# Kernel tuning notes

Hardware: AMD Instinct MI355X
Metric: run time of the kernel (lower is better)

Reference implementation:

```python
import jax, jax.numpy as jnp
from jax import lax
import numpy as np

D_MODEL = 1024
BATCH = 4
SEQ = 4096
DEPTH = 4
DEC_BATCH = 8
DEC_SEQ = 8192

N_EVEN = (DEPTH + 1) // 2
N_ODD = DEPTH // 2
NORM_EPS = 1e-6
CHUNK = 64
Q_BLOCK = 128

GLA_HEADS = 4
GLA_DK = D_MODEL // 8
GLA_DV = D_MODEL // 4
GLA_LR = 16
GLA_GATE_NORM = 16.0
GLA_K_TOT = GLA_HEADS * GLA_DK
GLA_V_TOT = GLA_HEADS * GLA_DV

POOL_GROUPS = 4
POOL_WINDOWS = (2, 4, 8, 16)
POOL_DG = D_MODEL // 8
POOL_W = POOL_GROUPS * POOL_DG

MLA_HEADS = 8
MLA_NOPE = D_MODEL // 16
MLA_ROPE = D_MODEL // 32
MLA_DV = D_MODEL // 16
MLA_Q_LORA = 3 * D_MODEL // 8
MLA_KV_LORA = D_MODEL // 4
MLA_W = MLA_HEADS * MLA_DV
ROPE_THETA = 10000.0

ML_HEADS = 4
ML_DH = D_MODEL // 8
ML_W = ML_HEADS * ML_DH

E_SPLITS = (GLA_K_TOT, GLA_K_TOT, GLA_V_TOT, GLA_V_TOT, 2 * GLA_LR, POOL_W, POOL_W)
E_COLS = sum(E_SPLITS)
E_OUT = GLA_V_TOT + POOL_W
O_SPLITS = (MLA_Q_LORA, MLA_KV_LORA, MLA_ROPE, MLA_W, ML_W, ML_W, ML_W, ML_W, 4 * ML_HEADS, ML_W)
O_COLS = sum(O_SPLITS)
O_OUT = MLA_W + ML_W


F32 = jnp.float32


def rmsnorm(x, g):
    xf = x.astype(F32)
    y = xf * lax.rsqrt(jnp.mean(xf * xf, axis=-1, keepdims=True) + NORM_EPS) * g.astype(F32)
    return y.astype(x.dtype)


def head_rmsnorm(o, g):
    y = o * lax.rsqrt(jnp.mean(o * o, axis=-1, keepdims=True) + NORM_EPS) * g.astype(F32)
    B, H, S, d = y.shape
    return y.transpose(0, 2, 1, 3).reshape(B, S, H * d)


def split_cols(z, sizes):
    idx = [int(i) for i in np.cumsum(sizes)[:-1]]
    return jnp.split(z, idx, axis=-1)


def to_heads(t, n_heads):
    B, S, _ = t.shape
    return t.reshape(B, S, n_heads, -1).transpose(0, 2, 1, 3)


def flip_seq(t):
    return jnp.flip(t, axis=2)


def chunk_first(t):
    B, H, S = t.shape[:3]
    t = t.reshape(B, H, S // CHUNK, CHUNK, *t.shape[3:])
    return jnp.moveaxis(t, 2, 0)


def chunk_last(t):
    t = jnp.moveaxis(t, 0, 2)
    B, H, N, L = t.shape[:4]
    return t.reshape(B, H, N * L, *t.shape[4:])


def gla_scan(q, k, v, log_a, inclusive):
    B, H, S, dk = q.shape
    dv = v.shape[-1]
    mask = jnp.tril(jnp.ones((CHUNK, CHUNK), bool), 0 if inclusive else -1)

    def step(state, inp):
        qc, kc, vc, ac = inp
        b = jnp.cumsum(ac, axis=-2)
        b_last = b[..., -1:, :]
        qe = qc * jnp.exp(b)
        a = jnp.einsum('bhid,bhjd->bhij', qe, kc * jnp.exp(-b))
        a = jnp.where(mask, a, 0.0)
        o = jnp.einsum('bhij,bhjv->bhiv', a, vc) + jnp.einsum('bhid,bhdv->bhiv', qe, state)
        state = (jnp.exp(b_last)[..., 0, :, None] * state
                 + jnp.einsum('bhjd,bhjv->bhdv', kc * jnp.exp(b_last - b), vc))
        return state, o

    init = jnp.zeros((B, H, dk, dv), F32)
    _, o = lax.scan(step, init, (chunk_first(q), chunk_first(k), chunk_first(v), chunk_first(log_a)))
    return chunk_last(o)


def mlstm_scan(q, k, v, log_i, log_f, inclusive):
    B, H, S, dk = q.shape
    dv = v.shape[-1]
    mask = jnp.tril(jnp.ones((CHUNK, CHUNK), bool), 0 if inclusive else -1)

    def step(carry, inp):
        C, n, m = carry
        qc, kc, vc, li, lf = inp
        b = jnp.cumsum(lf, axis=-1)
        g = b[..., -1]
        d = jnp.where(mask, b[..., :, None] - b[..., None, :] + li[..., None, :], -jnp.inf)
        inter = b + m[..., None]
        m_t = jnp.maximum(inter, jnp.max(d, axis=-1))
        s = jnp.einsum('bhid,bhjd->bhij', qc, kc) * jnp.exp(d - m_t[..., None])
        e = jnp.exp(inter - m_t)
        num = jnp.einsum('bhij,bhjv->bhiv', s, vc) + e[..., None] * jnp.einsum('bhid,bhdv->bhiv', qc, C)
        den = jnp.sum(s, axis=-1) + e * jnp.einsum('bhid,bhd->bhi', qc, n)
        h = num / jnp.maximum(jnp.abs(den), jnp.exp(-m_t))[..., None]
        lw = g[..., None] - b + li
        m_new = jnp.maximum(g + m, jnp.max(lw, axis=-1))
        wk = jnp.exp(lw - m_new[..., None])
        decay = jnp.exp(g + m - m_new)
        C = decay[..., None, None] * C + jnp.einsum('bhj,bhjd,bhjv->bhdv', wk, kc, vc)
        n = decay[..., None] * n + jnp.einsum('bhj,bhjd->bhd', wk, kc)
        return (C, n, m_new), h

    init = (jnp.zeros((B, H, dk, dv), F32), jnp.zeros((B, H, dk), F32), jnp.zeros((B, H), F32))
    _, h = lax.scan(step, init, (chunk_first(q), chunk_first(k), chunk_first(v),
                                 chunk_first(log_i), chunk_first(log_f)))
    return chunk_last(h)


def multiscale_pool(u, pool_w, pool_scale):
    B, S, _ = u.shape
    ug = u.astype(F32).reshape(B, S, POOL_GROUPS, POOL_DG)
    cs = jnp.concatenate([jnp.zeros_like(ug[:, :1]), jnp.cumsum(ug, axis=1)], axis=1)
    pos = jnp.arange(S)
    outs = []
    for gi, w in enumerate(POOL_WINDOWS):
        lo = jnp.clip(pos - w // 2, 0, S)
        hi = jnp.clip(pos + w // 2, 0, S)
        csg = cs[:, :, gi]
        win_sum = jnp.take(csg, hi, axis=1) - jnp.take(csg, lo, axis=1)
        cnt = (hi - lo).astype(F32)[None, :, None]
        outs.append(win_sum / cnt - ug[:, :, gi])
    pooled = jnp.stack(outs, axis=2)
    mixed = jnp.einsum('bsgc,gcd->bsgd', pooled, pool_w.astype(F32)).reshape(B, S, POOL_W)
    return mixed * pool_scale.astype(F32)


def rope_tables(S):
    inv = ROPE_THETA ** (-jnp.arange(0, MLA_ROPE, 2, dtype=F32) / MLA_ROPE)
    ang = jnp.arange(S, dtype=F32)[:, None] * inv[None, :]
    return jnp.cos(ang), jnp.sin(ang)


def apply_rope(x, cos, sin):
    xf = x.astype(F32)
    x1, x2 = jnp.split(xf, 2, axis=-1)
    return jnp.concatenate([x1 * cos - x2 * sin, x2 * cos + x1 * sin], axis=-1).astype(x.dtype)


def mla_attention(q_nope, q_rope, k_nope, k_rope, v):
    B, S, H, _ = q_nope.shape
    scale = (MLA_NOPE + MLA_ROPE) ** -0.5
    nb = S // Q_BLOCK

    def blocks(t):
        return jnp.moveaxis(t.reshape(B, nb, Q_BLOCK, *t.shape[2:]), 1, 0)

    def attend(qs):
        qn, qr = qs
        s = (jnp.einsum('bqhd,bkhd->bhqk', qn, k_nope, preferred_element_type=F32)
             + jnp.einsum('bqhr,bkr->bhqk', qr, k_rope, preferred_element_type=F32)) * scale
        p = jax.nn.softmax(s, axis=-1)
        return jnp.einsum('bhqk,bkhd->bqhd', p.astype(v.dtype), v)

    o = lax.map(attend, (blocks(q_nope), blocks(q_rope)))
    return jnp.moveaxis(o, 0, 1).reshape(B, S, H * MLA_DV)


def even_layer(h, w_in, a_up, a_bias, gla_norm_g, pool_w, pool_scale, w_out):
    B, S, _ = h.shape
    z = h @ w_in
    q, k, v, gla_gate, a_lr, pool_u, pool_gate = split_cols(z, E_SPLITS)
    q = to_heads(q, GLA_HEADS).astype(F32) * GLA_DK ** -0.5
    k = to_heads(k, GLA_HEADS).astype(F32)
    v = to_heads(v, GLA_HEADS).astype(F32)
    lr_f, lr_b = jnp.split(a_lr, 2, axis=-1)
    log_a_f = jax.nn.log_sigmoid((lr_f @ a_up[0] + a_bias[0]).astype(F32)) / GLA_GATE_NORM
    log_a_b = jax.nn.log_sigmoid((lr_b @ a_up[1] + a_bias[1]).astype(F32)) / GLA_GATE_NORM
    log_a_f = to_heads(log_a_f, GLA_HEADS)
    log_a_b = to_heads(log_a_b, GLA_HEADS)
    o = (gla_scan(q, k, v, log_a_f, True)
         + flip_seq(gla_scan(flip_seq(q), flip_seq(k), flip_seq(v), flip_seq(log_a_b), False)))
    gla_out = head_rmsnorm(o, gla_norm_g).astype(h.dtype) * jax.nn.silu(gla_gate)
    pool_out = multiscale_pool(pool_u, pool_w, pool_scale).astype(h.dtype) * jax.nn.silu(pool_gate)
    return jnp.concatenate([gla_out, pool_out], axis=-1) @ w_out


def odd_layer(h, cos, sin, w_in, q_norm_g, q_up, kv_norm_g, kv_up, if_bias, ml_norm_g, w_out):
    B, S, _ = h.shape
    z = h @ w_in
    cq, ckv, k_rope, mla_gate, mq, mk, mv, mo, mif, ml_gate = split_cols(z, O_SPLITS)
    qh = (rmsnorm(cq, q_norm_g) @ q_up).reshape(B, S, MLA_HEADS, MLA_NOPE + MLA_ROPE)
    q_nope, q_rope = qh[..., :MLA_NOPE], qh[..., MLA_NOPE:]
    kvh = (rmsnorm(ckv, kv_norm_g) @ kv_up).reshape(B, S, MLA_HEADS, MLA_NOPE + MLA_DV)
    k_nope, v_mla = kvh[..., :MLA_NOPE], kvh[..., MLA_NOPE:]
    q_rope = apply_rope(q_rope, cos[:, None, :], sin[:, None, :])
    k_rope = apply_rope(k_rope, cos, sin)
    mla_out = mla_attention(q_nope, q_rope, k_nope, k_rope, v_mla) * jax.nn.silu(mla_gate)
    q = to_heads(mq, ML_HEADS).astype(F32)
    k = to_heads(mk, ML_HEADS).astype(F32) * ML_DH ** -0.5
    v = to_heads(mv, ML_HEADS).astype(F32)
    gates = (mif.astype(F32) + if_bias.astype(F32)).reshape(B, S, 4, ML_HEADS).transpose(2, 0, 3, 1)
    li_f, li_b = gates[0], gates[1]
    lf_f, lf_b = jax.nn.log_sigmoid(gates[2]), jax.nn.log_sigmoid(gates[3])
    hm = (mlstm_scan(q, k, v, li_f, lf_f, True)
          + flip_seq(mlstm_scan(flip_seq(q), flip_seq(k), flip_seq(v), flip_seq(li_b), flip_seq(lf_b), False)))
    ml_out = head_rmsnorm(hm, ml_norm_g) * jax.nn.sigmoid(mo.astype(F32))
    ml_out = ml_out.astype(h.dtype) * jax.nn.silu(ml_gate)
    return jnp.concatenate([mla_out.astype(h.dtype), ml_out], axis=-1) @ w_out


def trunk(x, norm_g, final_norm_g, e_w_in, e_gla_a_up, e_gla_a_bias, e_gla_norm_g, e_pool_w,
          e_pool_scale, e_w_out, o_w_in, o_q_norm_g, o_q_up, o_kv_norm_g, o_kv_up, o_if_bias,
          o_mlstm_norm_g, o_w_out):
    S = x.shape[1]
    cos, sin = rope_tables(S)
    for layer in range(DEPTH):
        h = rmsnorm(x, norm_g[layer])
        i = layer // 2
        if layer % 2 == 0:
            y = even_layer(h, e_w_in[i], e_gla_a_up[i], e_gla_a_bias[i], e_gla_norm_g[i],
                           e_pool_w[i], e_pool_scale[i], e_w_out[i])
        else:
            y = odd_layer(h, cos, sin, o_w_in[i], o_q_norm_g[i], o_q_up[i], o_kv_norm_g[i], o_kv_up[i],
                          o_if_bias[i], o_mlstm_norm_g[i], o_w_out[i])
        x = x + y.astype(x.dtype)
    return rmsnorm(x, final_norm_g)


def setup_inputs(seed: int = 0) -> dict:
    key = jax.random.key(seed)
    ks = jax.random.split(key, 24)
# ... rest of the reference not shown
```

## Files before the change

kernel.hip:

```cpp
#include <hip/hip_runtime.h>
#include <hip/hip_cooperative_groups.h>
#include <cstdio>
namespace cg = cooperative_groups;

#ifndef SINGLE_LAUNCH
#define SINGLE_LAUNCH 1
#endif
#ifndef PHMASK
#define PHMASK 0xFFFF
#endif
#define PH_ON(b) ((PHMASK >> (b)) & 1)
#ifndef PROBE_GEMM
#define PROBE_GEMM 0
#endif
#ifndef PROBE_ATTN
#define PROBE_ATTN 0
#endif
#ifndef PROBE_CHAIN
#define PROBE_CHAIN 0
#endif
#ifndef PROBE_A
#define PROBE_A 0
#endif
#ifndef PROBE_B
// ... 770 lines not shown
#pragma unroll
    for (int dt = 0; dt < 2; ++dt)
#pragma unroll
      for (int j = 0; j < 4; ++j) sSt[(16 * vt + 4 * g + j) * 136 + 32 * w + 16 * dt + c] = f2bf(S[vt][dt][j]);
  lds_barrier();
  f32x4 o[2];
  o[0] = zero4(); o[1] = zero4();
#pragma unroll
  for (int ks = 0; ks < 4; ++ks)
#pragma unroll
    for (int vt = 0; vt < 2; ++vt) {
      bf16x8 sf = *(const bf16x8*)(sSt + (16 * vt + c) * 136 + 32 * ks + 8 * g);
      o[vt] = mfma16(r.aq[ks], sf, o[vt]);
    }
#pragma unroll
  for (int dt = 0; dt < 2; ++dt)
#pragma unroll
    for (int vt = 0; vt < 2; ++vt) {
      f32x4 a = S[vt][dt];
#pragma unroll
      for (int k2 = 0; k2 < 2; ++k2) a = mfma16(r.vf[vt][k2], r.kf[dt][k2], a);
      S[vt][dt] = a * r.eb[dt];
    }
#pragma unroll
  for (int vt = 0; vt < 2; ++vt)
#pragma unroll
    for (int j = 0; j < 4; ++j)
      if (!dry) p.TMP[(size_t)(tokc + 16 * w + 4 * g + j) * 1024 + h * 256 + sl * 32 + 16 * vt + c] = f2bf(bf2f((bf16_t)told[vt][j]) + o[vt][j]);
}

__device__ void gla_chain_item(const Params& p, int li, int item, char* smem, bool dry = false) {
  const int tid = otid(), lane = tid & 63, w = tid >> 6, c = lane & 15, g = lane >> 4;
  const int xr = item >> 3;
  const int pair = (item & 7) + 8 * (xr >> 3), sl = xr & 7;
  const int s = pair < 32 ? 4 + (pair >> 2) : ((pair - 32) >> 2);
  const int h = pair & 3;
  const int tok0 = s < 4 ? s * 4096 : T_P + (s - 4) * 8192;
  const int len = s < 4 ? 4096 : 8192;
  const int N = len / 64;
  bf16_t* sSt0 = (bf16_t*)smem;
  bf16_t* sSt1 = sSt0 + 32 * 136;
  f32x4 Sf[2][2], Sb[2][2];
#pragma unroll
  for (int a = 0; a < 2; ++a)
#pragma unroll
    for (int b = 0; b < 2; ++b) { Sf[a][b] = zero4(); Sb[a][b] = zero4(); }
  GlaRegs rf, rb;
  __syncthreads();
  gla_chain_load<0>(p, h, sl, tok0, w, c, g, rf);
  for (int step = 0; step < N; ++step) {
    const int tf = tok0 + step * 64, tb = tok0 + (N - 1 - step) * 64;
    gla_chain_load<1>(p, h, sl, tb, w, c, g, rb);
    gla_chain_compute(p, h, sl, tf, w, c, g, rf, Sf, sSt0, dry, step == (N >> 1));
    if (step + 1 < N) gla_chain_load<0>(p, h, sl, tf + 64, w, c, g, rf);
    gla_chain_compute(p, h, sl, tb, w, c, g, rb, Sb, sSt1, dry, false);
  }
}

__device__ void pool_item(const Params& p, int li, int item, char* smem, bool dry = false) {
  const int tid = otid(), lane = tid & 63, w = tid >> 6, c = lane & 15, g = lane >> 4;
  const int gi = item & 3;
  const int tile = item >> 2;
  const int tokc = tile * 64;
  const int pos0 = seq_pos(tokc);
  const int len = tokc < T_P ? 4096 : 8192;
  float* sU = (float*)smem;
  bf16_t* sP = (bf16_t*)(sU + 80 * 128);
  __syncthreads();
  for (int idx = tid; idx < 80 * 128; idx += 256) {
    int r = idx >> 7, ch = idx & 127;
    int pos = pos0 - 8 + r;
    float v = 0.f;
    if (pos >= 0 && pos < len) v = bf2f(p.PUb[(long)(tokc - 8 + r) * 512 + gi * 128 + ch]);
    sU[idx] = v;
  }
  __syncthreads();
  {
    const int ch = tid & 127, th = tid >> 7;
    const int half = 1 << gi;
    for (int t = th * 32; t < th * 32 + 32; ++t) {
      int pos = pos0 + t;
      int lo = max(pos - half, 0), hi = min(pos + half, len);
      float s = 0.f;
      for (int q = lo; q < hi; ++q) s += sU[(q - pos0 + 8) * 128 + ch];
      float pooled = s / (float)(hi - lo) - sU[(t + 8) * 128 + ch];
      sP[t * 136 + ch] = f2bf(pooled);
    }
  }
  __syncthreads();
  f32x4 acc[8];
#pragma unroll
  for (int dt = 0; dt < 8; ++dt) acc[dt] = zero4();
  const bf16_t* PW = p.PoolWT + (long)(li * 4 + gi) * 128 * 128;
#pragma unroll
  for (int ks = 0; ks < 4; ++ks) {
    bf16x8 af = *(const bf16x8*)(sP + (16 * w + c) * 136 + 32 * ks + 8 * g);
#pragma unroll
    for (int dt = 0; dt < 8; ++dt) {
      bf16x8 bw = *(const bf16x8*)(PW + (long)(16 * dt + c) * 128 + 32 * ks + 8 * g);
      acc[dt] = mfma16(af, bw, acc[dt]);
    }
  }
#pragma unroll
  for (int dt = 0; dt < 8; ++dt) {
    const int d = gi * 128 + 16 * dt + c;
    const float sc = p.e_pool_scale[li * 512 + d];
#pragma unroll
    for (int j = 0; j < 4; ++j) {
      const long addr = (long)(tokc + 16 * w + 4 * g + j) * 512 + d;
      float gt = bf2f(p.PGb[addr]);
      if (!dry) p.PGb[addr] = f2bf(acc[dt][j] * sc * siluf_(gt));
    }
  }
}

__device__ void ml_intra_item(const Params& p, int li, int item, char* smem) {
  const int tid = otid(), lane = tid & 63, w = tid >> 6, c = lane & 15, g = lane >> 4;
  const int ci = item >> 2, h = item & 3;
  const int tokc = ci * 64;
  const float kscale = 0.08838834764831845f;
  bf16_t* sA = (bf16_t*)smem;
  float* sBv = (float*)(sA + 2 * 64 * 72);
  float* sCB = sBv + 128;
  __syncthreads();
  if (w < 2) {
    const int dir = w;
    const float bi = p.o_if_bias[li * 16 + dir * 4 + h];
    const float bff = p.o_if_bias[li * 16 + 8 + dir * 4 + h];
    const float* mf = p.MIF + (size_t)(tokc + lane) * 16;
    const float liv = mf[dir * 4 + h] + bi;
    const float lfv = logsig_fast(mf[8 + dir * 4 + h] + bff);
    float ps = lfv;
#pragma unroll
    for (int d = 1; d < 64; d <<= 1) {
      float t = bperm(lane - d, ps);
      if (lane >= d) ps += t;
    }
    const float total = __int_as_float(__builtin_amdgcn_readlane(__float_as_int(ps), 63));
    const float b = (dir == 0) ? ps : (total - ps + lfv);
    const float cB = liv - b;
    sBv[dir * 64 + lane] = b;
    sCB[dir * 64 + lane] = cB;
    const size_t so = (size_t)(dir * 4 + h) * T_TOK + tokc + lane;
    p.EBI[so] = __expf(b);
    p.WKg[so] = __expf(total + cB) * kscale;
    if (lane == 0) p.DEC[(dir * 4 + h) * 1280 + ci] = __expf(total);
  }
  f32x4 accA[4];
#pragma unroll
  for (int jt = 0; jt < 4; ++jt) accA[jt] = zero4();
#pragma unroll
  for (int ks = 0; ks < 4; ++ks) {
    bf16x8 aq = *(const bf16x8*)(p.MQb + (size_t)(tokc + 16 * w + c) * 512 + h * 128 + 32 * ks + 8 * g);
#pragma unroll
    for (int jt = 0; jt < 4; ++jt) {
      bf16x8 bk = *(const bf16x8*)(p.MKb + (size_t)(tokc + 16 * jt + c) * 512 + h * 128 + 32 * ks + 8 * g);
      accA[jt] = mfma16(aq, bk, accA[jt]);
    }
  }
  __syncthreads();
#pragma unroll
  for (int dir = 0; dir < 2; ++dir)
#pragma unroll
    for (int jt = 0; jt < 4; ++jt)
#pragma unroll
      for (int j = 0; j < 4; ++j) {
        const int i = 16 * w + 4 * g + j, jj = 16 * jt + c;
        const bool keep = (dir == 0) ? (jj <= i) : (jj > i);
        const float sv = keep ? accA[jt][j] * kscale * __expf(sBv[dir * 64 + i] + sCB[dir * 64 + jj]) : 0.f;
        sA[dir * 64 * 72 + i * 72 + jj] = f2bf(sv);
      }
  __syncthreads();
  bf16x8 ones = zero8();
  if (c == 0) {
#pragma unroll
    for (int e = 0; e < 8; ++e) ones[e] = (short)0x3F80;
  }
#pragma unroll
  for (int dir = 0; dir < 2; ++dir) {
    bf16_t* NUMI = dir ? p.NUMIb : p.NUMIf;
    bf16x8 af[2];
#pragma unroll
    for (int k2 = 0; k2 < 2; ++k2) af[k2] = *(const bf16x8*)(sA + dir * 64 * 72 + (16 * w + c) * 72 + 32 * k2 + 8 * g);
    f32x4 dn = zero4();
    dn = mfma16(af[0], ones, dn);
    dn = mfma16(af[1], ones, dn);
    if (c == 0) {
#pragma unroll
      for (int j = 0; j < 4; ++j) p.DENI[(size_t)(dir * 4 + h) * T_TOK + tokc + 16 * w + 4 * g + j] = dn[j];
    }
    bf16_t* sO = sA + 2 * 64 * 72 + 512;
#pragma unroll 4
    for (int vt = 0; vt < 8; ++vt) {
      f32x4 a = zero4();
#pragma unroll
      for (int k2 = 0; k2 < 2; ++k2) {
        bf16x8 vfr = *(const bf16x8*)(p.MVt + (size_t)(h * 128 + 16 * vt + c) * T_TOK + tokc + 32 * k2 + 8 * g);
        a = mfma16(af[k2], vfr, a);
      }
#pragma unroll
      for (int j = 0; j < 4; ++j) sO[(16 * w + 4 * g + j) * 136 + 16 * vt + c] = f2bf(a[j]);
    }
    __syncthreads();
#pragma unroll
    for (int i = 0; i < 4; ++i) {
      const int id = tid + 256 * i;
      const int row = id >> 4, c8 = id & 15;
      *(bf16x8*)(NUMI + (size_t)(tokc + row) * 512 + h * 128 + 8 * c8) = *(const bf16x8*)(sO + row * 136 + 8 * c8);
    }
    __syncthreads();
  }
}

struct MlRegs {
  bf16x8 aq[4];
  bf16x8 vf[2];
  bf16x8 kf[2][2];
  f32x4 wk[2][2];
  f32x4 ebi, deni;
  float dec;
  unsigned numi[4];
};

template <int DIR>
__device__ __forceinline__ void ml_chain_load(const Params& p, int h, int sl, int tokc, int w, int c, int g, MlRegs& r) {
#pragma unroll
  for (int ks = 0; ks < 4; ++ks) r.aq[ks] = *(const bf16x8*)(p.MQb + (size_t)(tokc + 16 * w + c) * 512 + h * 128 + 32 * ks + 8 * g);
#pragma unroll
  for (int k2 = 0; k2 < 2; ++k2)
    r.vf[k2] = *(const bf16x8*)(p.MVt + (size_t)(h * 128 + sl * 16 + c) * T_TOK + tokc + 32 * k2 + 8 * g);
#pragma unroll
  for (int dt = 0; dt < 2; ++dt)
#pragma unroll
    for (int k2 = 0; k2 < 2; ++k2)
      r.kf[dt][k2] = *(const bf16x8*)(p.MKt + (size_t)(h * 128 + 32 * w + 16 * dt + c) * T_TOK + tokc + 32 * k2 + 8 * g);
  const size_t so = (size_t)(DIR * 4 + h) * T_TOK + tokc;
#pragma unroll
  for (int k2 = 0; k2 < 2; ++k2) {
    r.wk[k2][0] = *(const f32x4*)(p.WKg + so + 32 * k2 + 8 * g);
    r.wk[k2][1] = *(const f32x4*)(p.WKg + so + 32 * k2 + 8 * g + 4);
  }
  r.ebi = *(const f32x4*)(p.EBI + so + 16 * w + 4 * g);
  r.deni = *(const f32x4*)(p.DENI + so + 16 * w + 4 * g);
  r.dec = p.DEC[(DIR * 4 + h) * 1280 + (tokc >> 6)];
  const bf16_t* NUMI = DIR ? p.NUMIb : p.NUMIf;
#pragma unroll
  for (int j = 0; j < 4; ++j) r.numi[j] = NUMI[(size_t)(tokc + 16 * w + 4 * g + j) * 512 + h * 128 + sl * 16 + c];
}

template <int DIR>
__device__ __forceinline__ void ml_chain_compute(const Params& p, int h, int sl, int tokc, int lane, int w, int c, int g, const MlRegs& r,
                                                 f32x4 (&C)[2][2], bf16_t* sCt, bool dry) {
  bf16_t* NUMI = DIR ? p.NUMIb : p.NUMIf;
  unsigned numi[4];
#pragma unroll
  for (int j = 0; j < 4; ++j) numi[j] = r.numi[j];
#pragma unroll
  for (int vt = 0; vt < 2; ++vt)
#pragma unroll
    for (int dt = 0; dt < 2; ++dt)
#pragma unroll
      for (int j = 0; j < 4; ++j) sCt[(16 * vt + 4 * g + j) * 136 + 32 * w + 16 * dt + c] = f2bf(C[vt][dt][j]);
  bf16x8 vfw[2][2];
#pragma unroll
  for (int k2 = 0; k2 < 2; ++k2) {
    float wv[8];
#pragma unroll
    for (int e = 0; e < 4; ++e) { wv[e] = r.wk[k2][0][e]; wv[4 + e] = r.wk[k2][1][e]; }
#pragma unroll
    for (int e = 0; e < 8; ++e) vfw[0][k2][e] = (short)f2bf(bf2f((bf16_t)r.vf[k2][e]) * wv[e]);
#pragma unroll
    for (int e = 0; e < 8; ++e) vfw[1][k2][e] = (c == 0) ? (short)f2bf(wv[e]) : (short)0;
  }
  lds_barrier();
  f32x4 o2[2];
  o2[0] = zero4(); o2[1] = zero4();
#pragma unroll
  for (int ks = 0; ks < 4; ++ks)
#pragma unroll
    for (int vt = 0; vt < 2; ++vt) {
      bf16x8 cf = *(const bf16x8*)(sCt + (16 * vt + c) * 136 + 32 * ks + 8 * g);
      o2[vt] = mfma16(r.aq[ks], cf, o2[vt]);
    }
#pragma unroll
  for (int dt = 0; dt < 2; ++dt)
#pragma unroll
    for (int vt = 0; vt < 2; ++vt) {
      f32x4 a = C[vt][dt] * r.dec;
#pragma unroll
      for (int k2 = 0; k2 < 2; ++k2) a = mfma16(vfw[vt][k2], r.kf[dt][k2], a);
      C[vt][dt] = a;
    }
#pragma unroll
  for (int j = 0; j < 4; ++j) {
    const float e = r.ebi[j];
    float den = e * o2[1][j];
    den = bperm(lane & 48, den) + r.deni[j];
    const float inv = 1.f / fmaxf(fabsf(den), 1.f);
    const float hv = (bf2f((bf16_t)numi[j]) + e * o2[0][j]) * inv;
    if (!dry) NUMI[(size_t)(tokc + 16 * w + 4 * g + j) * 512 + h * 128 + sl * 16 + c] = f2bf(hv);
  }
}

__device__ void ml_chain_item(const Params& p, int li, int item, char* smem, bool dry = false) {
  const int tid = otid(), lane = tid & 63, w = tid >> 6, c = lane & 15, g = lane >> 4;
  const int xr = item >> 3;
  const int pair = (item & 7) + 8 * (xr >> 3), sl = xr & 7;
  const int s = pair < 32 ? 4 + (pair >> 2) : ((pair - 32) >> 2);
  const int h = pair & 3;
  const int tok0 = s < 4 ? s * 4096 : T_P + (s - 4) * 8192;
  const int len = s < 4 ? 4096 : 8192;
  const int N = len / 64;
  bf16_t* sCt0 = (bf16_t*)smem;
  bf16_t* sCt1 = sCt0 + 32 * 136;
  f32x4 Cf[2][2], Cb[2][2];
#pragma unroll
  for (int a = 0; a < 2; ++a)
#pragma unroll
    for (int b = 0; b < 2; ++b) { Cf[a][b] = zero4(); Cb[a][b] = zero4(); }
  MlRegs rf, rb;
  __syncthreads();
  ml_chain_load<0>(p, h, sl, tok0, w, c, g, rf);
  for (int step = 0; step < N; ++step) {
    const int tf = tok0 + step * 64, tb = tok0 + (N - 1 - step) * 64;
    ml_chain_load<1>(p, h, sl, tb, w, c, g, rb);
    ml_chain_compute<0>(p, h, sl, tf, lane, w, c, g, rf, Cf, sCt0, dry);
    if (step + 1 < N) ml_chain_load<0>(p, h, sl, tf + 64, w, c, g, rf);
    ml_chain_compute<1>(p, h, sl, tb, lane, w, c, g, rb, Cb, sCt1, dry);
  }
}

#define ATTN_GLOAD(KT)                                                                              \
  {                                                                                                 \
    const long kb = tok0 + (KT) * 64;                                                               \
    rk0 = *(const bf16x8*)(p.KNb + (kb + (tid >> 3)) * 512 + head * 64 + 8 * (tid & 7));            \
    rk1 = *(const bf16x8*)(p.KNb + (kb + 32 + (tid >> 3)) * 512 + head * 64 + 8 * (tid & 7));       \
    rkr = *(const bf16x8*)(p.KRb + (kb + (tid >> 2)) * 32 + 8 * (tid & 3));                          \
    rv0 = *(const bf16x8*)(p.VtA + (long)(head * 64 + (tid >> 3)) * T_TOK + kb + 8 * (tid & 7));     \
    rv1 = *(const bf16x8*)(p.VtA + (long)(head * 64 + 32 + (tid >> 3)) * T_TOK + kb + 8 * (tid & 7)); \
  }
__device__ void attn_item(const Params& p, int item, char* smem, bool dry = false) {
  const int tid = otid(), lane = tid & 63, w = tid >> 6, c = lane & 15, g = lane >> 4;
  int s, head, qb;
  {
    const int x = item / 320, t = item % 320;
    if (t < 256) { const int pair = x + 8 * (t >> 5); qb = t & 31; s = 4 + (pair >> 3); head = pair & 7; }
    else { const int t2 = t - 256; const int pair = x + 8 * (t2 >> 4); qb = t2 & 15; s = pair >> 3; head = pair & 7; }
  }
  const int tok0 = s < 4 ? s * 4096 : T_P + (s - 4) * 8192;
  const int len = s < 4 ? 4096 : 8192;
  const int nkv = len / 64;
  bf16_t* sK = (bf16_t*)smem;
  bf16_t* sVt = sK + 64 * 104;
  const int qrow0 = tok0 + qb * 256 + 64 * w;
  bf16_t* sQr = sVt + 64 * 72;
  bf16x8 qf[4][2];
#pragma unroll
  for (int nt = 0; nt < 4; ++nt) {
#pragma unroll
    for (int ks = 0; ks < 2; ++ks)
      qf[nt][ks] = *(const bf16x8*)(p.Qa + (long)(qrow0 + 16 * nt + c) * 768 + head * 96 + 32 * ks + 8 * g);
    bf16x8 qr = *(const bf16x8*)(p.Qa + (long)(qrow0 + 16 * nt + c) * 768 + head * 96 + 64 + 8 * g);
    *(bf16x8*)(sQr + ((w * 4 + nt) * 64 + lane) * 8) = qr;
  }
  f32x4 ot[4][4];
#pragma unroll
  for (int vt = 0; vt < 4; ++vt)
#pragma unroll
    for (int nt = 0; nt < 4; ++nt) ot[vt][nt] = zero4();
  float mrun[4] = {-1e30f, -1e30f, -1e30f, -1e30f}, lrun[4] = {0.f, 0.f, 0.f, 0.f};
  bf16x8 rk0, rk1, rkr, rv0, rv1;
  ATTN_GLOAD(0)
  for (int kt = 0; kt < nkv; ++kt) {
    __syncthreads();
    *(bf16x8*)(sK + (tid >> 3) * 104 + 8 * (tid & 7)) = rk0;
    *(bf16x8*)(sK + (32 + (tid >> 3)) * 104 + 8 * (tid & 7)) = rk1;
    *(bf16x8*)(sK + (tid >> 2) * 104 + 64 + 8 * (tid & 3)) = rkr;
    *(bf16x8*)(sVt + (tid >> 3) * 72 + 8 * (tid & 7)) = rv0;
    *(bf16x8*)(sVt + (32 + (tid >> 3)) * 72 + 8 * (tid & 7)) = rv1;
    __syncthreads();
    if (kt + 1 < nkv) ATTN_GLOAD(kt + 1)
#pragma unroll 1
    for (int half = 0; half < 2; ++half) {
      f32x4 st[2][4];
#pragma unroll
      for (int k4 = 0; k4 < 2; ++k4)
#pragma unroll
        for (int nt = 0; nt < 4; ++nt) st[k4][nt] = zero4();
#pragma unroll
      for (int ks = 0; ks < 2; ++ks)
#pragma unroll
        for (int k4 = 0; k4 < 2; ++k4) {
          bf16x8 kf = *(const bf16x8*)(sK + (32 * half + 16 * k4 + c) * 104 + 32 * ks + 8 * g);
#pragma unroll
          for (int nt = 0; nt < 4; ++nt) st[k4][nt] = mfma16(kf, qf[nt][ks], st[k4][nt]);
        }
      {
        bf16x8 kr0 = *(const bf16x8*)(sK + (32 * half + c) * 104 + 64 + 8 * g);
        bf16x8 kr1 = *(const bf16x8*)(sK + (32 * half + 16 + c) * 104 + 64 + 8 * g);
#pragma unroll
        for (int nt = 0; nt < 4; ++nt) {
          bf16x8 qr = *(const bf16x8*)(sQr + ((w * 4 + nt) * 64 + lane) * 8);
          st[0][nt] = mfma16(kr0, qr, st[0][nt]);
          st[1][nt] = mfma16(kr1, qr, st[1][nt]);
        }
      }
      __builtin_amdgcn_sched_barrier(0);
      bf16x8 pb[4];
#pragma unroll
      for (int nt = 0; nt < 4; ++nt) {
        float mx = -1e30f;
#pragma unroll
        for (int k4 = 0; k4 < 2; ++k4)
#pragma unroll
          for (int j = 0; j < 4; ++j) mx = fmaxf(mx, st[k4][nt][j]);
        mx = rowmax4(mx);
        const float mn = fmaxf(mrun[nt], mx);
        const float alpha = __builtin_amdgcn_exp2f(mrun[nt] - mn);
        mrun[nt] = mn;
        float psum = 0.f;
#pragma unroll
        for (int k4 = 0; k4 < 2; ++k4)
#pragma unroll
          for (int j = 0; j < 4; ++j) {
            float pv = __builtin_amdgcn_exp2f(st[k4][nt][j] - mn);
            st[k4][nt][j] = pv;
            psum += pv;
          }
        lrun[nt] = lrun[nt] * alpha + psum;
#pragma unroll
        for (int vt = 0; vt < 4; ++vt) ot[vt][nt] = ot[vt][nt] * alpha;
        typedef __attribute__((ext_vector_type(4))) unsigned u32x4;
        u32x4 pk;
        pk[0] = pk2bf(st[0][nt][0], st[0][nt][1]);
        pk[1] = pk2bf(st[0][nt][2], st[0][nt][3]);
        pk[2] = pk2bf(st[1][nt][0], st[1][nt][1]);
        pk[3] = pk2bf(st[1][nt][2], st[1][nt][3]);
        pb[nt] = __builtin_bit_cast(bf16x8, pk);
      }
      __builtin_amdgcn_sched_barrier(0);
#pragma unroll
      for (int vt = 0; vt < 4; ++vt) {
        us4 lo = *(const us4*)(sVt + (16 * vt + c) * 72 + 32 * half + 4 * g);
        us4 hi = *(const us4*)(sVt + (16 * vt + c) * 72 + 32 * half + 16 + 4 * g);
        bf16x8 av;
#pragma unroll
        for (int e = 0; e < 4; ++e) { av[e] = (short)lo[e]; av[4 + e] = (short)hi[e]; }
#pragma unroll
        for (int nt = 0; nt < 4; ++nt) ot[vt][nt] = mfma16(av, pb[nt], ot[vt][nt]);
      }
    }
  }
#pragma unroll
  for (int nt = 0; nt < 4; ++nt) {
    float lt = lrun[nt];
    lt += sxor(lt, 16, lane);
    lt += sxor(lt, 32, lane);
    const float inv = 1.f / lt;
    const long tok = qrow0 + 16 * nt + c;
#pragma unroll
    for (int vt = 0; vt < 4; ++vt) {
      bf16_t* gp = p.MGb + tok * 512 + head * 64 + 16 * vt + 4 * g;
      us4 gt = *(const us4*)gp;
      us4 o;
#pragma unroll
      for (int j = 0; j < 4; ++j) o[j] = f2bf(ot[vt][nt][j] * inv * siluf_(bf2f(gt[j])));
      if (!dry) *(us4*)gp = o;
    }
  }
}

__device__ void phase_gla_combine(const Params& p, int li, bool dry = false) {
  const int tid_ = otid(); const int lane = tid_ & 63, w = tid_ >> 6;
  for (int tok = blockIdx.x * 4 + w; tok < T_TOK; tok += gridDim.x * 4) {
    const bf16_t* tp = p.TMP + (long)tok * 1024 + 16 * lane;
    bf16_t* gp = p.Gb + (long)tok * 1024 + 16 * lane;
    bf16x8 o0 = *(const bf16x8*)tp, o1 = *(const bf16x8*)(tp + 8);
    bf16x8 g0 = *(const bf16x8*)gp, g1 = *(const bf16x8*)(gp + 8);
    float ov[16], gv[16];
#pragma unroll
    for (int e = 0; e < 8; ++e) {
      ov[e] = bf2f((bf16_t)o0[e]); ov[8 + e] = bf2f((bf16_t)o1[e]);
      gv[e] = bf2f((bf16_t)g0[e]); gv[8 + e] = bf2f((bf16_t)g1[e]);
    }
    float ss = 0.f;
#pragma unroll
    for (int e = 0; e < 16; ++e) ss += ov[e] * ov[e];
    ss += sxor(ss, 1, lane); ss += sxor(ss, 2, lane); ss += sxor(ss, 4, lane); ss += sxor(ss, 8, lane);
    const float rs = rsqrtf(ss * (1.f / 256.f) + EPS);
    const float* ng = p.e_gla_norm_g + li * 256 + ((16 * lane) & 255);
    bf16x8 r0, r1;
#pragma unroll
    for (int e = 0; e < 8; ++e) {
      r0[e] = (short)f2bf(ov[e] * rs * ng[e] * siluf_(gv[e]));
      r1[e] = (short)f2bf(ov[8 + e] * rs * ng[8 + e] * siluf_(gv[8 + e]));
    }
    if (!dry) { *(bf16x8*)gp = r0;
    *(bf16x8*)(gp + 8) = r1; }
  }
}

__device__ void phase_ml_combine(const Params& p, int li, bool dry = false) {
  const int tid_ = otid(); const int lane = tid_ & 63, w = tid_ >> 6;
  for (int tok = blockIdx.x * 4 + w; tok < T_TOK; tok += gridDim.x * 4) {
    const long off = (long)tok * 512 + 8 * lane;
    bf16x8 hv = *(const bf16x8*)(p.NUMIf + off);
    bf16x8 hb = *(const bf16x8*)(p.NUMIb + off);
    bf16x8 mo = *(const bf16x8*)(p.MOb + off);
    bf16x8 mg = *(const bf16x8*)(p.MLGb + off);
    float hf[8];
    float ss = 0.f;
#pragma unroll
    for (int e = 0; e < 8; ++e) { hf[e] = bf2f((bf16_t)hv[e]) + bf2f((bf16_t)hb[e]); ss += hf[e] * hf[e]; }
    ss += sxor(ss, 1, lane); ss += sxor(ss, 2, lane); ss += sxor(ss, 4, lane); ss += sxor(ss, 8, lane);
    const float rs = rsqrtf(ss * (1.f / 128.f) + EPS);
    const float* ng = p.o_ml_norm_g + li * 128 + ((8 * lane) & 127);
    bf16x8 r;
#pragma unroll
    for (int e = 0; e < 8; ++e)
      r[e] = (short)f2bf(hf[e] * rs * ng[e] * sigmoidf_(bf2f((bf16_t)mo[e])) * siluf_(bf2f((bf16_t)mg[e])));
    if (!dry) *(bf16x8*)(p.MLGb + off) = r;
  }
}

__device__ void phase_final(const Params& p, bool dry = false) {
  const int tid_ = otid(); const int lane = tid_ & 63, w = tid_ >> 6;
  for (int tok = blockIdx.x * 4 + w; tok < T_TOK; tok += gridDim.x * 4) {
    float* xp = p.out + (long)tok * DM;
    float4 v[4];
    float ss = 0.f;
#pragma unroll
    for (int i = 0; i < 4; ++i) {
      v[i] = *(const float4*)(xp + 4 * lane + 256 * i);
      ss += v[i].x * v[i].x + v[i].y * v[i].y + v[i].z * v[i].z + v[i].w * v[i].w;
    }
#pragma unroll
    for (int d = 1; d < 64; d <<= 1) ss += sxor(ss, d, lane);
    const float rs = rsqrtf(ss * (1.f / 1024.f) + EPS);
#pragma unroll
    for (int i = 0; i < 4; ++i) {
      float4 gq = *(const float4*)(p.final_norm_g + 4 * lane + 256 * i);
      float4 o;
      o.x = v[i].x * rs * gq.x; o.y = v[i].y * rs * gq.y; o.z = v[i].z * rs * gq.z; o.w = v[i].w * rs * gq.w;
      if (!dry) *(float4*)(xp + 4 * lane + 256 * i) = o;
    }
  }
}

__device__ void run_phase(const Params& p, int ph, char* smem) {
  if (ph == 0) { if (PH_ON(0)) phase_prep(p, smem); return; }
  if (ph == NPHASE - 1) { if (PROBE_B) phase_final(p, true); if (PH_ON(11)) phase_final(p); return; }
  const int q = ph - 1;
  const int layer = (q < 5) ? 0 : (q < 12) ? 1 : (q < 17) ? 2 : 3;
  const int sub = (q < 5) ? q : (q < 12) ? q - 5 : (q < 17) ? q - 12 : q - 17;
  const int li = layer >> 1;
  const float* xa = (layer == 0) ? p.x_prompt : p.out;
  const float* xb = (layer == 0) ? p.x_sample : p.out + (long)T_P * DM;
  if ((layer & 1) == 0) {
    if (sub == 0) {
      EpiEvenIn e{p.Qb, p.Kt, p.VtE, p.Gb, p.LRb, p.PUb, p.PGb};
      if (PH_ON(1)) gemm_phase<3, 8>(T_TOK / 128, NE_PAD / 256, DM, p.WinE + (long)li * NE_PAD * DM, p.SSQ, nullptr, p.TMP, DM, DM, p.TMP, DM, e, smem);
    } else if (sub == 1) {
      for (int item = blockIdx.x; item < 5120; item += gridDim.x)
        if (PH_ON(2)) gla_intra_item(p, li, item, smem);
    } else if (sub == 2) {
      __shared__ int s_pitem;
      if ((int)blockIdx.x < 384) { if (PH_ON(2)) gla_chain_item(p, li, blockIdx.x, smem, false); }
      for (;;) {
        __syncthreads();
        if (threadIdx.x == 0) s_pitem = atomicAdd(p.counters + 16 + li, 1);
        __syncthreads();
        const int item = s_pitem;
        if (item >= 5120) break;
        if (PH_ON(3)) pool_item(p, li, item, smem);
      }
    } else if (sub == 3) {
      if (PROBE_B) phase_gla_combine(p, li, true);
      if (PH_ON(4)) phase_gla_combine(p, li);
    } else {
      EpiOut e{xa, xb, p.out, false, p.NUMIf, p.SSQ};
      if (PH_ON(5)) gemm_phase<1, 8>(T_TOK / 128, DM / 256, 1536, p.WoutE + (long)li * DM * 1536, nullptr, nullptr, p.Gb, 1024, 1024, p.PGb, 512, e, smem);
    }
  } else {
    if (sub == 0) {
      EpiOddIn e{p.CQb, p.CKVb, p.KRb, p.MGb, p.MQb, p.MKb, p.MKt, p.MVt, p.MOb, p.MLGb, p.MIF};
      if (PH_ON(6)) gemm_phase<3, 8>(T_TOK / 128, NO_PAD / 256, DM, p.WinO + (long)li * NO_PAD * DM, p.SSQ, nullptr, p.NUMIf, DM, DM, p.NUMIf, DM, e, smem);
    } else if (sub == 1) {
      for (int rep = 0; rep < 1 + PROBE_A; ++rep)
      for (int item = blockIdx.x; item < 5120; item += gridDim.x)
        if (PH_ON(8)) ml_intra_item(p, li, item, smem);
    } else if (sub == 2) {
      for (int rep = PROBE_MLCHAIN ? 0 : 1; rep < 2; ++rep)
      for (int item = blockIdx.x; item < 384; item += gridDim.x)
        if (PH_ON(8)) ml_chain_item(p, li, item, smem, rep == 0);
    } else if (sub == 3) {
      if (PROBE_B) phase_ml_combine(p, li, true);
      if (PH_ON(10)) phase_ml_combine(p, li);
    } else if (sub == 4) {
      EpiQUp eq{p.Qa};
      if (PH_ON(7)) gemm_phase<2, 4>(T_TOK / 128, 768 / 128, 384, p.QupT + (long)li * 768 * 384, nullptr, nullptr, p.CQb, 384, 384, p.CQb, 384, eq, smem);
      EpiKVUp ek{p.KNb, p.VtA};
      if (PH_ON(7)) gemm_phase<2, 4>(T_TOK / 128, 1024 / 128, 256, p.KVupT + (long)li * 1024 * 256, nullptr, nullptr, p.CKVb, 256, 256, p.CKVb, 256, ek, smem);
    } else if (sub == 5) {
      __shared__ int s_item;
      for (;;) {
        __syncthreads();
        if (threadIdx.x == 0) s_item = atomicAdd(p.counters + li * 8 + (blockIdx.x & 7), 1);
        __syncthreads();
        const int item = s_item;
        if (item >= 320) break;
        if (PH_ON(9)) attn_item(p, (blockIdx.x & 7) * 320 + item, smem);
      }
    } else {
      EpiOut e{xa, xb, p.out, false, (layer == 3) ? nullptr : p.TMP, p.SSQ};
      if (PH_ON(5)) gemm_phase<1, 8>(T_TOK / 128, DM / 256, 1024, p.WoutO + (long)li * DM * 1024, nullptr, nullptr, p.MGb, 512, 512, p.MLGb, 512, e, smem);
    }
  }
}

__global__ void __launch_bounds__(256, 2) mega_kernel(Params p) {
  extern __shared__ __attribute__((aligned(16))) char smem[];
  cg::grid_group grid = cg::this_grid();
  __shared__ uint4 xb_words;
  if (threadIdx.x == 0) xb_words = make_uint4(0u, 0u, 0u, 0u);
  __syncthreads();
  XcdBarrier xb = xcd_barrier_post(p.bar, (volatile LAS unsigned*)&xb_words);
  for (int ph = p.ph_lo; ph < p.ph_hi; ++ph) {
    if (ph > p.ph_lo) {
      if (ph == p.ph_lo + 1) grid.sync();
      else xcd_barrier(xb);
    }
    run_phase(p, ph, smem);
  }
}

extern "C" void kernel_launch(void* const* d_in, const int* in_sizes, int n_in, void* d_out, int out_size, void* d_ws,
                              size_t ws_size, hipStream_t stream) {
  static int grid_blocks = 0;
  if (!grid_blocks) {
    int dev = 0, cus = 0, per_cu = 0;
    hipGetDevice(&dev);
    hipDeviceGetAttribute(&cus, hipDeviceAttributeMultiprocessorCount, dev);
    hipFuncSetAttribute((const void*)mega_kernel, hipFuncAttributeMaxDynamicSharedMemorySize, LDS_BYTES);
    hipOccupancyMaxActiveBlocksPerMultiprocessor(&per_cu, (const void*)mega_kernel, 256, LDS_BYTES);
    if (per_cu < 1) per_cu = 1;
    if (per_cu > 2) per_cu = 2;
    grid_blocks = cus * per_cu;
    fprintf(stderr, "kernel_launch: cus %d per_cu %d grid %d ws %zu\n", cus, per_cu, grid_blocks, ws_size);
  }
  Params p{};
  const float** pin = (const float**)&p;
  for (int i = 0; i < 19; ++i) pin[i] = (const float*)d_in[i];
  p.out = (float*)d_out;
  char* ws = (char*)d_ws;
  size_t off = 0;
  auto take = [&](size_t bytes) { char* r = ws + off; off += (bytes + 255) & ~(size_t)255; return r; };
  p.WinE = (bf16_t*)take((size_t)2 * NE_PAD * DM * 2);
  p.WinO = (bf16_t*)take((size_t)2 * NO_PAD * DM * 2);
  p.WoutE = (bf16_t*)take((size_t)2 * DM * 1536 * 2);
  p.WoutO = (bf16_t*)take((size_t)2 * DM * 1024 * 2);
  p.QupT = (bf16_t*)take((size_t)2 * 768 * 384 * 2);
  p.KVupT = (bf16_t*)take((size_t)2 * 1024 * 256 * 2);
  p.PoolWT = (bf16_t*)take((size_t)2 * 4 * 128 * 128 * 2);
  p.AupT = (bf16_t*)take((size_t)2 * 2 * 512 * 32 * 2);
  p.counters = (int*)take(256);
  p.bar = (unsigned*)take((size_t)XCD_BAR_WORDS * 4);
  p.SSQ = (float*)take((size_t)T_TOK * 8 * 4);
  const size_t act0 = off;
  const size_t T = T_TOK;
  p.Gb = (bf16_t*)take(T * 1024 * 2);
  p.PGb = (bf16_t*)take(T * 512 * 2);
  p.Qb = (bf16_t*)take(T * 512 * 2);
  p.Kt = (bf16_t*)take(T * 512 * 2);
  p.QEb = (bf16_t*)take(T * 512 * 2);
  p.KdTb = (bf16_t*)take(T * 512 * 2);
  p.EB = (float*)take((size_t)2 * 1280 * 512 * 4);
  p.VtE = (bf16_t*)take(T * 1024 * 2);
  p.LRb = (bf16_t*)take(T * 32 * 2);
  p.PUb = (bf16_t*)take(T * 512 * 2);
  p.TMP = (bf16_t*)take(T * 1024 * 2);
  const size_t even_end = off;
  off = act0;
  p.MGb = (bf16_t*)take(T * 512 * 2);
  p.MLGb = (bf16_t*)take(T * 512 * 2);
  p.CQb = (bf16_t*)take(T * 384 * 2);
  p.CKVb = (bf16_t*)take(T * 256 * 2);
  p.KRb = (bf16_t*)take(T * 32 * 2);
  const size_t r2 = off;
  p.MQb = (bf16_t*)take(T * 512 * 2);
  p.MKb = (bf16_t*)take(T * 512 * 2);
  p.MKt = (bf16_t*)take(T * 512 * 2);
  p.MVt = (bf16_t*)take(T * 512 * 2);
  p.MOb = (bf16_t*)take(T * 512 * 2);
  p.NUMIf = (bf16_t*)take(T * 512 * 2);
  p.NUMIb = (bf16_t*)take(T * 512 * 2);
  p.MIF = (float*)take(T * 16 * 4);
  p.EBI = (float*)take(T * 8 * 4);
  p.WKg = (float*)take(T * 8 * 4);
  p.DENI = (float*)take(T * 8 * 4);
  p.DEC = (float*)take((size_t)8 * 1280 * 4);
  const size_t r2_end = off;
  off = r2;
  p.Qa = (bf16_t*)take(T * 768 * 2);
  p.KNb = (bf16_t*)take(T * 512 * 2);
  p.VtA = (bf16_t*)take(T * 512 * 2);
  if (off < r2_end) off = r2_end;
  const size_t odd_end = off;
  const size_t need = even_end > odd_end ? even_end : odd_end;
  if (need > ws_size) {
    fprintf(stderr, "kernel_launch: workspace too small: need %zu have %zu\n", need, ws_size);
    return;
  }
  hipMemsetAsync(p.bar, 0, (size_t)XCD_BAR_WORDS * 4, stream);
#if SINGLE_LAUNCH
  p.ph_lo = 0;
  p.ph_hi = NPHASE;
  void* args[] = {&p};
  hipError_t e = hipLaunchCooperativeKernel((const void*)mega_kernel, dim3(grid_blocks), dim3(256), args, LDS_BYTES, stream);
  if (e != hipSuccess) fprintf(stderr, "cooperative launch failed: %s (grid %d)\n", hipGetErrorString(e), grid_blocks);
#else
  for (int ph = 0; ph < NPHASE; ++ph) {
    p.ph_lo = ph;
    p.ph_hi = ph + 1;
    hipLaunchKernelGGL(mega_kernel, dim3(grid_blocks), dim3(256), LDS_BYTES, stream, p);
  }
#endif
}
```

Baseline: 16.00 ms.

## Split mLSTM chain scan into separate forward and backward work items

```diff
diff --git a/kernel.hip b/kernel.hip
--- a/kernel.hip
+++ b/kernel.hip
@@ -1096,32 +1096,42 @@
   }
 }
 
+template <int DIR>
+__device__ __forceinline__ void ml_chain_run(const Params& p, int h, int sl, int tok0, int N, int lane, int w, int c, int g, bf16_t* sCt0, bool dry) {
+  bf16_t* sCt1 = sCt0 + 32 * 136;
+  f32x4 C[2][2];
+#pragma unroll
+  for (int a = 0; a < 2; ++a)
+#pragma unroll
+    for (int b = 0; b < 2; ++b) C[a][b] = zero4();
+  MlRegs r0, r1;
+  ml_chain_load<DIR>(p, h, sl, tok0 + (DIR ? N - 1 : 0) * 64, w, c, g, r0);
+  for (int n = 0; n < N; n += 2) {
+    const int c0 = DIR ? N - 1 - n : n;
+    const int c1 = DIR ? N - 2 - n : n + 1;
+    const int n2 = min(n + 2, N - 1);
+    const int c2 = DIR ? N - 1 - n2 : n2;
+    ml_chain_load<DIR>(p, h, sl, tok0 + c1 * 64, w, c, g, r1);
+    ml_chain_compute<DIR>(p, h, sl, tok0 + c0 * 64, lane, w, c, g, r0, C, sCt0, dry);
+    ml_chain_load<DIR>(p, h, sl, tok0 + c2 * 64, w, c, g, r0);
+    ml_chain_compute<DIR>(p, h, sl, tok0 + c1 * 64, lane, w, c, g, r1, C, sCt1, dry);
+  }
+}
+
 __device__ void ml_chain_item(const Params& p, int li, int item, char* smem, bool dry = false) {
   const int tid = otid(), lane = tid & 63, w = tid >> 6, c = lane & 15, g = lane >> 4;
-  const int xr = item >> 3;
-  const int pair = (item & 7) + 8 * (xr >> 3), sl = xr & 7;
+  int pair, within;
+  if (item < 512) { const int r = item >> 3; pair = (item & 7) + 8 * (r >> 4); within = r & 15; }
+  else { const int it = item - 512; const int r = it >> 3; pair = 32 + (it & 7) + 8 * (r >> 4); within = r & 15; }
+  const int sl = within & 7, dir = within >> 3;
   const int s = pair < 32 ? 4 + (pair >> 2) : ((pair - 32) >> 2);
   const int h = pair & 3;
   const int tok0 = s < 4 ? s * 4096 : T_P + (s - 4) * 8192;
-  const int len = s < 4 ? 4096 : 8192;
-  const int N = len / 64;
+  const int N = (s < 4 ? 4096 : 8192) / 64;
   bf16_t* sCt0 = (bf16_t*)smem;
-  bf16_t* sCt1 = sCt0 + 32 * 136;
-  f32x4 Cf[2][2], Cb[2][2];
-#pragma unroll
-  for (int a = 0; a < 2; ++a)
-#pragma unroll
-    for (int b = 0; b < 2; ++b) { Cf[a][b] = zero4(); Cb[a][b] = zero4(); }
-  MlRegs rf, rb;
   __syncthreads();
-  ml_chain_load<0>(p, h, sl, tok0, w, c, g, rf);
-  for (int step = 0; step < N; ++step) {
-    const int tf = tok0 + step * 64, tb = tok0 + (N - 1 - step) * 64;
-    ml_chain_load<1>(p, h, sl, tb, w, c, g, rb);
-    ml_chain_compute<0>(p, h, sl, tf, lane, w, c, g, rf, Cf, sCt0, dry);
-    if (step + 1 < N) ml_chain_load<0>(p, h, sl, tf + 64, w, c, g, rf);
-    ml_chain_compute<1>(p, h, sl, tb, lane, w, c, g, rb, Cb, sCt1, dry);
-  }
+  if (dir == 0) ml_chain_run<0>(p, h, sl, tok0, N, lane, w, c, g, sCt0, dry);
+  else ml_chain_run<1>(p, h, sl, tok0, N, lane, w, c, g, sCt0, dry);
 }
 
 #define ATTN_GLOAD(KT)                                                                              \
@@ -1359,7 +1369,7 @@
         if (PH_ON(2)) gla_intra_item(p, li, item, smem);
     } else if (sub == 2) {
       __shared__ int s_pitem;
-      if ((int)blockIdx.x < 384) { if (PH_ON(2)) gla_chain_item(p, li, blockIdx.x, smem, false); }
+      for (int item = blockIdx.x; item < 384; item += gridDim.x) { if (PH_ON(2)) gla_chain_item(p, li, item, smem, false); }
       for (;;) {
         __syncthreads();
         if (threadIdx.x == 0) s_pitem = atomicAdd(p.counters + 16 + li, 1);
@@ -1384,9 +1394,8 @@
       for (int item = blockIdx.x; item < 5120; item += gridDim.x)
         if (PH_ON(8)) ml_intra_item(p, li, item, smem);
     } else if (sub == 2) {
-      for (int rep = PROBE_MLCHAIN ? 0 : 1; rep < 2; ++rep)
-      for (int item = blockIdx.x; item < 384; item += gridDim.x)
-        if (PH_ON(8)) ml_chain_item(p, li, item, smem, rep == 0);
+      for (int item = blockIdx.x; item < 768; item += gridDim.x)
+        if (PH_ON(8)) ml_chain_item(p, li, item, smem, false);
     } else if (sub == 3) {
       if (PROBE_B) phase_ml_combine(p, li, true);
       if (PH_ON(10)) phase_ml_combine(p, li);
```

Result: no change. 15.86 ms (-0.9%).
